# Performance work log

Hardware: AMD Instinct MI355X
Metric: run time of the kernel (lower is better)

## Reference

```python
import math
import jax, jax.numpy as jnp
from jax import lax

D_MODEL = 1024
BATCH = 4
SEQ = 8192
DEPTH = 2

HEAD_DIM = 64
N_META = 16
BLOCK_Q = 128
N_PAD = BLOCK_Q - N_META
NEG = -1e30
SB_HEADS = (D_MODEL // 2) // HEAD_DIM
SB_W = SB_HEADS * HEAD_DIM
DIFF_HEADS = (D_MODEL // 2) // (2 * HEAD_DIM)
DIFF_W = DIFF_HEADS * 2 * HEAD_DIM
EVEN_IN = 3 * SB_W + 3 * DIFF_W
FOX_HEADS = (D_MODEL // 2) // HEAD_DIM
FOX_W = FOX_HEADS * HEAD_DIM
S5_CHANNELS = D_MODEL // 2
S5_GROUP = 16
S5_GROUPS = S5_CHANNELS // S5_GROUP
S5_STATE = 64
ODD_IN = 3 * FOX_W + FOX_HEADS + S5_CHANNELS
D_FF = -(-8 * D_MODEL // (3 * 256)) * 256
N_EVEN = (DEPTH + 1) // 2
N_ODD = DEPTH // 2


def rms_norm(x, g, eps=1e-6):
    xf = x.astype(jnp.float32)
    y = xf * lax.rsqrt(jnp.mean(xf * xf, axis=-1, keepdims=True) + eps)
    return (y * g.astype(jnp.float32)).astype(x.dtype)


def sweep_blocks(block_fn, n_pos):
    starts = jnp.arange(n_pos // BLOCK_Q, dtype=jnp.int32) * BLOCK_Q
    out = lax.map(block_fn, starts)
    nb, b, bq, h, dv = out.shape
    return jnp.transpose(out, (1, 0, 2, 3, 4)).reshape(b, nb * bq, h, dv)


def stick_breaking_attention(q, k, v):
    L = q.shape[1]
    scale = HEAD_DIM ** -0.5
    kpos = jnp.arange(L)

    def block(start):
        qb = lax.dynamic_slice_in_dim(q, start, BLOCK_Q, axis=1)
        qpos = start + jnp.arange(BLOCK_Q)
        logits = jnp.einsum('bqhd,bkhd->bhqk', qb, k).astype(jnp.float32) * scale
        mask = (kpos[None, :] < qpos[:, None]) & (kpos[None, :] >= N_PAD)
        log_beta = jax.nn.log_sigmoid(logits)
        log_1m = jnp.where(mask, jax.nn.log_sigmoid(-logits), 0.0)
        log_w = log_beta + lax.cumsum(log_1m, axis=3, reverse=True) - log_1m
        w = jnp.where(mask, jnp.exp(log_w), 0.0)
        return jnp.einsum('bhqk,bkhd->bqhd', w.astype(v.dtype), v)

    return sweep_blocks(block, L)


def differential_attention(q, k, v, lam):
    L = q.shape[1]
    scale = HEAD_DIM ** -0.5
    kpos = jnp.arange(L)

    def block(start):
        qb = lax.dynamic_slice_in_dim(q, start, BLOCK_Q, axis=1)
        qpos = start + jnp.arange(BLOCK_Q)
        logits = jnp.einsum('bqhcd,bkhcd->bhcqk', qb, k).astype(jnp.float32) * scale
        mask = (kpos[None, :] <= qpos[:, None]) & (kpos[None, :] >= N_PAD)
        p = jax.nn.softmax(jnp.where(mask, logits, NEG), axis=-1)
        w = p[:, :, 0] - lam * p[:, :, 1]
        return jnp.einsum('bhqk,bkhe->bqhe', w.astype(v.dtype), v)

    return sweep_blocks(block, L)


def forgetting_attention(q, k, v, log_f):
    L = q.shape[1]
    scale = HEAD_DIM ** -0.5
    kpos = jnp.arange(L)
    f_cum = jnp.transpose(jnp.cumsum(log_f, axis=1), (0, 2, 1))

    def block(start):
        qb = lax.dynamic_slice_in_dim(q, start, BLOCK_Q, axis=1)
        fq = lax.dynamic_slice_in_dim(f_cum, start, BLOCK_Q, axis=2)
        qpos = start + jnp.arange(BLOCK_Q)
        logits = (jnp.einsum('bqhd,bkhd->bhqk', qb, k).astype(jnp.float32) * scale
                  + fq[..., :, None] - f_cum[..., None, :])
        mask = (kpos[None, :] <= qpos[:, None]) & (kpos[None, :] >= N_PAD)
        p = jax.nn.softmax(jnp.where(mask, logits, NEG), axis=-1)
        return jnp.einsum('bhqk,bkhd->bqhd', p.astype(v.dtype), v)

    return sweep_blocks(block, L)


def s5_glu(u, lam_re, lam_im, log_dt, b_re, b_im, c_re, c_im, d_skip, w_glu, b_glu):
    bsz, L, _ = u.shape
    f32 = jnp.float32
    uf = u.astype(f32).reshape(bsz, L, S5_GROUPS, S5_GROUP)
    lre, lim = lam_re.astype(f32), lam_im.astype(f32)
    dt = jnp.exp(log_dt.astype(f32))[:, None]
    mag = jnp.exp(lre * dt)
    a_re, a_im = mag * jnp.cos(lim * dt), mag * jnp.sin(lim * dt)
    den = lre * lre + lim * lim
    g_re = ((a_re - 1.0) * lre + a_im * lim) / den
    g_im = (a_im * lre - (a_re - 1.0) * lim) / den
    br, bi = b_re.astype(f32), b_im.astype(f32)
    bb_re = g_re[..., None] * br - g_im[..., None] * bi
    bb_im = g_re[..., None] * bi + g_im[..., None] * br
    bu_re = jnp.einsum('blgh,gph->blgp', uf, bb_re)
    bu_im = jnp.einsum('blgh,gph->blgp', uf, bb_im)
    shape_a = (1, L, S5_GROUPS, S5_STATE)
    a_re_l = jnp.broadcast_to(a_re[None, None], shape_a)
    a_im_l = jnp.broadcast_to(a_im[None, None], shape_a)

    def combine(e1, e2):
        a1r, a1i, b1r, b1i = e1
        a2r, a2i, b2r, b2i = e2
        return (a2r * a1r - a2i * a1i, a2r * a1i + a2i * a1r,
                a2r * b1r - a2i * b1i + b2r, a2r * b1i + a2i * b1r + b2i)

    _, _, x_re, x_im = lax.associative_scan(combine, (a_re_l, a_im_l, bu_re, bu_im), axis=1)
    y = (jnp.einsum('blgp,ghp->blgh', x_re, c_re.astype(f32))
         - jnp.einsum('blgp,ghp->blgh', x_im, c_im.astype(f32))
         + d_skip.astype(f32) * uf).reshape(bsz, L, S5_CHANNELS)
    y = jax.nn.gelu(y)
    out = y * jax.nn.sigmoid(y @ w_glu.astype(f32) + b_glu.astype(f32))
    return out.astype(u.dtype)


def even_mixer(h, w_in, w_out, lam_q1, lam_k1, lam_q2, lam_k2, subln_g, lam_init):
    bsz, L, _ = h.shape
    proj = h @ w_in
    sb_q, sb_k, sb_v, df_q, df_k, df_v = jnp.split(
        proj, [SB_W, 2 * SB_W, 3 * SB_W, 3 * SB_W + DIFF_W, 3 * SB_W + 2 * DIFF_W], axis=-1)
    hd = (bsz, L, SB_HEADS, HEAD_DIM)
    sb = stick_breaking_attention(sb_q.reshape(hd), sb_k.reshape(hd), sb_v.reshape(hd))
    f32 = jnp.float32
    lam = (jnp.exp(jnp.sum(lam_q1.astype(f32) * lam_k1.astype(f32)))
           - jnp.exp(jnp.sum(lam_q2.astype(f32) * lam_k2.astype(f32))) + lam_init)
    dqk = (bsz, L, DIFF_HEADS, 2, HEAD_DIM)
    df = differential_attention(df_q.reshape(dqk), df_k.reshape(dqk),
                                df_v.reshape(bsz, L, DIFF_HEADS, 2 * HEAD_DIM), lam)
    df = rms_norm(df, subln_g) * (1.0 - lam_init)
    cat = jnp.concatenate([sb.reshape(bsz, L, SB_W), df.reshape(bsz, L, DIFF_W).astype(h.dtype)], axis=-1)
    return cat @ w_out


def odd_mixer(h, w_in, w_out, b_f, lam_re, lam_im, log_dt, b_re, b_im, c_re, c_im, d_skip, w_glu, b_glu):
    bsz, L, _ = h.shape
    proj = h @ w_in
    q, k, v, f_logit, u = jnp.split(
        proj, [FOX_W, 2 * FOX_W, 3 * FOX_W, 3 * FOX_W + FOX_HEADS], axis=-1)
    hd = (bsz, L, FOX_HEADS, HEAD_DIM)
    log_f = jax.nn.log_sigmoid(f_logit.astype(jnp.float32) + b_f.astype(jnp.float32))
    fox = forgetting_attention(q.reshape(hd), k.reshape(hd), v.reshape(hd), log_f)
    ssm = s5_glu(u, lam_re, lam_im, log_dt, b_re, b_im, c_re, c_im, d_skip, w_glu, b_glu)
    cat = jnp.concatenate([fox.reshape(bsz, L, FOX_W), ssm], axis=-1)
    return cat @ w_out


def swiglu(h, w_gate_up, w_down):
    g, u = jnp.split(h @ w_gate_up, 2, axis=-1)
    return (jax.nn.silu(g) * u) @ w_down


def setup_inputs(seed: int = 0) -> dict:
    key = jax.random.key(seed)
    ks = jax.random.split(key, 32)
    f32 = jnp.float32
    nrm = lambda k, s, sc: jax.random.normal(k, s, f32) * sc
    n_idx = jnp.arange(S5_STATE, dtype=f32)
    return {
        "x": nrm(ks[0], (BATCH, SEQ, D_MODEL), 1.0),
        "meta_tokens": nrm(ks[1], (N_META, D_MODEL), 1.0),
        "norm_mix_g": 1.0 + nrm(ks[2], (DEPTH, D_MODEL), 0.01),
        "norm_ffn_g": 1.0 + nrm(ks[3], (DEPTH, D_MODEL), 0.01),
        "final_norm_g": 1.0 + nrm(ks[4], (D_MODEL,), 0.01),
        "even_w_in": nrm(ks[5], (N_EVEN, D_MODEL, EVEN_IN), D_MODEL ** -0.5),
        "even_w_out": nrm(ks[6], (N_EVEN, SB_W + DIFF_W, D_MODEL), (SB_W + DIFF_W) ** -0.5),
        "diff_lam_q1": nrm(ks[7], (N_EVEN, HEAD_DIM), 0.1),
        "diff_lam_k1": nrm(ks[8], (N_EVEN, HEAD_DIM), 0.1),
        "diff_lam_q2": nrm(ks[9], (N_EVEN, HEAD_DIM), 0.1),
        "diff_lam_k2": nrm(ks[10], (N_EVEN, HEAD_DIM), 0.1),
        "diff_subln_g": 1.0 + nrm(ks[11], (N_EVEN, 2 * HEAD_DIM), 0.01),
        "odd_w_in": nrm(ks[12], (N_ODD, D_MODEL, ODD_IN), D_MODEL ** -0.5),
        "odd_w_out": nrm(ks[13], (N_ODD, FOX_W + S5_CHANNELS, D_MODEL), (FOX_W + S5_CHANNELS) ** -0.5),
        "fox_b_f": jax.random.uniform(ks[14], (N_ODD, FOX_HEADS), f32, 1.0, 4.0),
        "s5_lam_re": -0.5 + nrm(ks[15], (N_ODD, S5_GROUPS, S5_STATE), 0.01),
        "s5_lam_im": math.pi * n_idx + nrm(ks[16], (N_ODD, S5_GROUPS, S5_STATE), 0.01),
        "s5_log_dt": jax.random.uniform(ks[17], (N_ODD, S5_GROUPS), f32, math.log(1e-3), math.log(1e-1)),
        "s5_b_re": nrm(ks[18], (N_ODD, S5_GROUPS, S5_STATE, S5_GROUP), (2 * S5_GROUP) ** -0.5),
        "s5_b_im": nrm(ks[19], (N_ODD, S5_GROUPS, S5_STATE, S5_GROUP), (2 * S5_GROUP) ** -0.5),
        "s5_c_re": nrm(ks[20], (N_ODD, S5_GROUPS, S5_GROUP, S5_STATE), S5_STATE ** -0.5),
        "s5_c_im": nrm(ks[21], (N_ODD, S5_GROUPS, S5_GROUP, S5_STATE), S5_STATE ** -0.5),
        "s5_d": nrm(ks[22], (N_ODD, S5_GROUPS, S5_GROUP), 1.0),
        "s5_w_glu": nrm(ks[23], (N_ODD, S5_CHANNELS, S5_CHANNELS), S5_CHANNELS ** -0.5),
        "s5_b_glu": nrm(ks[24], (N_ODD, S5_CHANNELS), 0.01),
        "ffn_w_gate_up": nrm(ks[25], (DEPTH, D_MODEL, 2 * D_FF), D_MODEL ** -0.5),
        "ffn_w_down": nrm(ks[26], (DEPTH, D_FF, D_MODEL), D_FF ** -0.5),
    }


def reference(x, meta_tokens, norm_mix_g, norm_ffn_g, final_norm_g,
              even_w_in, even_w_out, diff_lam_q1, diff_lam_k1, diff_lam_q2, diff_lam_k2, diff_subln_g,
              odd_w_in, odd_w_out, fox_b_f, s5_lam_re, s5_lam_im, s5_log_dt, s5_b_re, s5_b_im,
              s5_c_re, s5_c_im, s5_d, s5_w_glu, s5_b_glu, ffn_w_gate_up, ffn_w_down):
    bsz = x.shape[0]
    pad = jnp.zeros((bsz, N_PAD, D_MODEL), x.dtype)
    meta = jnp.broadcast_to(meta_tokens[None].astype(x.dtype), (bsz, N_META, D_MODEL))
    h = jnp.concatenate([pad, meta, x], axis=1)
    L = h.shape[1]
    valid = (jnp.arange(L) >= N_PAD).astype(x.dtype)[None, :, None]
    for i in range(DEPTH):
        j = i // 2
        hn = rms_norm(h, norm_mix_g[i])
        if i % 2 == 0:
            lam_init = 0.8 - 0.6 * math.exp(-0.3 * i)
            mix = even_mixer(hn, even_w_in[j], even_w_out[j], diff_lam_q1[j], diff_lam_k1[j],
                             diff_lam_q2[j], diff_lam_k2[j], diff_subln_g[j], lam_init)
        else:
            mix = odd_mixer(hn, odd_w_in[j], odd_w_out[j], fox_b_f[j], s5_lam_re[j], s5_lam_im[j],
                            s5_log_dt[j], s5_b_re[j], s5_b_im[j], s5_c_re[j], s5_c_im[j], s5_d[j],
                            s5_w_glu[j], s5_b_glu[j])
        h = h + mix * valid
        h = h + swiglu(rms_norm(h, norm_ffn_g[i]), ffn_w_gate_up[i], ffn_w_down[i]) * valid
    h = rms_norm(h, final_norm_g)
    return h[:, BLOCK_Q:]
```

## Files before the change

kernel.hip:

```cpp
#include <hip/hip_runtime.h>
#include <hip/hip_cooperative_groups.h>
#include <cstdio>
#include <cstdint>
namespace cg = cooperative_groups;

#define LAS __attribute__((address_space(3)))
constexpr int DM = 1024, NBATCH = 4, SEQ = 8192, LP = 8448, PADR = 240, NMETA = 16, MROWS = NBATCH * LP;
constexpr int DFF = 2816, NW = 8, NTHR = 512;
constexpr float C2 = 0.125f * 1.4426950408889634f;
constexpr float LOG2E = 1.4426950408889634f;
constexpr float RMS_EPS = 1e-6f;
constexpr int LDS_BYTES = 147456;

constexpr size_t MiB = 1u << 20;
constexpr size_t WS_CTL = 0;
constexpr size_t WS_SSQ = 1 * MiB;
constexpr size_t WS_F = 2 * MiB;
constexpr size_t WS_S5A = 4 * MiB;
constexpr size_t WS_S5BB = 4 * MiB + 65536;
constexpr size_t WS_S5CT = 4 * MiB + 65536 + 262144;
constexpr size_t WS_W1F = 4 * MiB + 65536 + 262144 + 131072;
constexpr size_t WS_W0IN = 6 * MiB, WS_W0OUT = 12 * MiB, WS_WGU0 = 14 * MiB, WS_WDN0 = 25 * MiB, WS_W1IN = 31 * MiB, WS_WGLU = 35 * MiB, WS_W1OUT = 36 * MiB, WS_WGU1 = 38 * MiB, WS_WDN1 = 49 * MiB;
constexpr size_t WS_H = 56 * MiB;
constexpr size_t WS_HB = 188 * MiB;
// ... 25 lines not shown
__device__ __forceinline__ float flog2(float x) { return __builtin_amdgcn_logf(x); }
namespace pg8 {
#define PG8_LAS __attribute__((address_space(3)))
typedef unsigned short bf16_t;
typedef short bf16x8 __attribute__((ext_vector_type(8)));
typedef float f32x4 __attribute__((ext_vector_type(4)));
typedef unsigned u32x4 __attribute__((ext_vector_type(4)));
constexpr int BM = 256, BK = 64, HALF = 128, HTB = HALF * BK * 2  , STAGE_BYTES = 8 * HTB, NXCD = 8, WGM = 8;

__host__ __device__ __forceinline__ int lds_byte(int r, int c) { const int st = (r >> 4) * 2 + (c >> 5), rr = r & 15, cc = c & 31, ob = rr * 64 + cc * 2; return st * 1024 + (ob ^ (((ob >> 9) & 1) << 5)); }
__host__ __device__ __forceinline__ void stage_rc(int b, int& R, int& C) { const int st = b / 1024, sb = b % 1024, swz = sb ^ (((sb >> 9) & 1) << 5); R = (st >> 1) * 16 + swz / 64; C = (st & 1) * 32 + (swz % 64) / 2; }
__host__ __device__ __forceinline__ int perm32(int rho) { const int n = rho >> 4, i = rho & 15; return 8 * (i >> 2) + 4 * n + (i & 3); }

struct Unit { int pm, pn; };
struct Gemm { const bf16_t* A; const bf16_t* Bt; int M, N, K; };

struct StaticOrder {
    int nM, nN, nwg, G, c;
    __host__ __device__ void init(int M, int N, int G_, int c_) { nM = M / BM; nN = N / BM; nwg = nM * nN; G = G_; c = c_; }
    __host__ __device__ bool next(int i, Unit& u) const {
        const long L = (long)i * G + c; if (L >= nwg) return false;
        int wgid = (int)L; { const int q = nwg / NXCD, r = nwg % NXCD, xcd = wgid % NXCD, off = wgid / NXCD; wgid = (xcd < r ? xcd * (q + 1) : r * (q + 1) + (xcd - r) * q) + off; }
        const int nig = WGM * nN, gid = wgid / nig, fm = gid * WGM, gsz = (nM - fm) < WGM ? (nM - fm) : WGM;
        u.pm = fm + ((wgid % nig) % gsz); u.pn = (wgid % nig) / gsz; return true;
    }
    __device__ __forceinline__ void a_ready(const Unit&) const {}
    __device__ __forceinline__ void done(const Unit&) const {}
};
__device__ __forceinline__ unsigned cvt_pk_bf16(float lo, float hi) { unsigned r; asm volatile("v_cvt_pk_bf16_f32 %0, %1, %2" : "=v"(r) : "v"(lo), "v"(hi)); return r; }
typedef float f32x2 __attribute__((ext_vector_type(2)));
struct EpiScaleBf16 {
    static constexpr bool PERM = true, AFTER_DRAIN = false;
    bf16_t* O; int ldc; const float* ssq;
    __device__ __forceinline__ void operator()(const f32x4 (&acc)[2][2][4][2], const Unit& u, int wr, int wc, int fr, int fq) const {
        const int col0 = u.pn * BM + wc * 32 + 8 * fq;
#pragma unroll
        for (int ai = 0; ai < 2; ++ai)
#pragma unroll
            for (int m = 0; m < 4; ++m) {
                const int row = u.pm * BM + ai * HALF + wr * 64 + m * 16 + fr;
                const float rs = __builtin_amdgcn_rsqf(__hip_atomic_load(ssq + row, __ATOMIC_RELAXED, __HIP_MEMORY_SCOPE_AGENT) * (1.0f / 1024.0f) + 1e-6f);
                bf16_t* rowp = O + (size_t)row * ldc + col0;
#pragma unroll
                for (int bj = 0; bj < 2; ++bj) { const f32x4 v0 = acc[ai][bj][m][0] * rs, v1 = acc[ai][bj][m][1] * rs;
                    u32x4 w; w.x = cvt_pk_bf16(v0[0], v0[1]); w.y = cvt_pk_bf16(v0[2], v0[3]); w.z = cvt_pk_bf16(v1[0], v1[1]); w.w = cvt_pk_bf16(v1[2], v1[3]);
                    *(u32x4*)(rowp + bj * HALF) = w; } }
    }
// ... 170 lines not shown
                    for (int n = 0; n < 2; ++n) acc[a][b][m][n] = (f32x4){0.f, 0.f, 0.f, 0.f};
        cur = nxt; cA = nA; cB = nB; ++ui;
        if constexpr (ALIGN_EPI) { if (wr == 1) PG8_BAR; }
    }
    PG8_WAIT_V(0);
    if constexpr (!ALIGN_EPI) { if (wr == 0) PG8_BAR; }
    PG8_BAR;
    if constexpr (Epi::AFTER_DRAIN) { E.fused(acc, cur, wr, wc, fr, fq, lds, wid, lane); S.done(cur); }
#undef PG8_SA
#undef PG8_SB
#undef PG8_STAGE
#undef PG8_LDA
#undef PG8_LDB
#undef PG8_MMA
#undef PG8_WAIT_V
#undef PG8_WAIT_L
#undef PG8_BAR
#undef PG8_SCHED
}
}
namespace att {
constexpr int KROW = 144, KBUF = 64 * KROW;
constexpr int VBUF = 16384;
constexpr int L_K = 0, L_V = 2 * KBUF, L_BIAS = L_V + 2 * VBUF, L_FLAG = L_BIAS + 2 * 64 * 4, L_MISC = L_FLAG + 64, L_END = L_MISC + 64;
__device__ __forceinline__ int crow(int r, int hi) { return (r & 3) + 8 * (r >> 2) + 4 * hi; }
__device__ __forceinline__ unsigned cvtpk(float lo, float hi) { unsigned r; asm volatile("v_cvt_pk_bf16_f32 %0, %1, %2" : "=v"(r) : "v"(lo), "v"(hi)); return r; }

struct Args { const bf16_t* qkv; int pitch; int rowb; int u; int qcol, kcol, vcol; const float* F; float kmax; };

template <int MODE, int NDV, bool BIAS>
__device__ __forceinline__ void run(LAS unsigned char* lds, const Args& a, f32x16 (&o)[NDV], float& l_out) {
    int tid_l = threadIdx.x; asm volatile("" : "+v"(tid_l));
    const int tid = tid_l, lane = tid & 63, w = __builtin_amdgcn_readfirstlane(tid >> 6), r32 = lane & 31, hi = lane >> 5;
    const int qmin = 256 * a.u + 32 * w, qpos = qmin + r32;
    constexpr int NV = NDV / 2;
    bf16x8 qf[4];
    { const bf16_t* qp = a.qkv + (size_t)(a.rowb + qpos) * a.pitch + a.qcol + 8 * hi;
#pragma unroll
      for (int d0 = 0; d0 < 4; ++d0) qf[d0] = *(const bf16x8*)(qp + 16 * d0); }
    float qkb = 0.f;
    if (BIAS) { float s2 = 0.f;
#pragma unroll
        for (int d0 = 0; d0 < 4; ++d0)
#pragma unroll
            for (int j = 0; j < 8; ++j) { const float qv = bf2f((unsigned short)qf[d0][j]); s2 += qv * qv; }
        s2 += __shfl_xor(s2, 32); qkb = sqrtf(s2) * a.kmax * 1.001f + 1e-3f; }
    const int kr = tid >> 3, kc = tid & 7;
    const bf16_t* kg = a.qkv + (size_t)(a.rowb + kr) * a.pitch + a.kcol + 8 * kc;
    const unsigned klds = kr * KROW + kc * 16;
    const bf16_t* vg[NV]; unsigned vlds[NV];
#pragma unroll
    for (int j = 0; j < NV; ++j) {
        int vr, ch; if (NDV == 2) { vr = tid >> 3; ch = tid & 7; } else { vr = (tid >> 4) + 32 * j; ch = tid & 15; }
        vg[j] = a.qkv + (size_t)(a.rowb + vr) * a.pitch + a.vcol + 8 * ch;
        vlds[j] = (vr >> 3) * (NDV * 512) + (ch >> 2) * 512 + (vr & 7) * 64 + (ch & 3) * 16;
    }
    const size_t tstride = (size_t)64 * a.pitch;
    float fq0 = 0.f; if (BIAS) fq0 = a.F[256 * a.u];
    const int ntile = 4 * a.u + 1;
#define ATT_TILE(i) ((MODE == 0 || BIAS) ? (4 * a.u + 3 - (i)) : (3 + (i)))
    u32x4 kreg, vreg[NV]; float breg = 0.f, ubn = 0.f;
#define ATT_LOAD(kt) do { kreg = *(const u32x4*)(kg + (size_t)(kt) * tstride); _Pragma("unroll") for (int j_ = 0; j_ < NV; ++j_) vreg[j_] = *(const u32x4*)(vg[j_] + (size_t)(kt) * tstride); \
        if (BIAS) { if (tid < 64) breg = (fq0 - a.F[64 * (kt) + tid]) * LOG2E; ubn = (fq0 - a.F[64 * (kt) + 63]) * LOG2E; } } while (0)
#define ATT_WRITE(b) do { *(LAS u32x4*)(lds + L_K + (b) * KBUF + klds) = kreg; _Pragma("unroll") for (int j_ = 0; j_ < NV; ++j_) *(LAS u32x4*)(lds + L_V + (b) * VBUF + vlds[j_]) = vreg[j_]; \
        if (BIAS) { if (tid < 64) *(LAS float*)(lds + L_BIAS + (b) * 256 + tid * 4) = breg; } } while (0)
#pragma unroll
    for (int c = 0; c < NDV; ++c)
#pragma unroll
        for (int r = 0; r < 16; ++r) o[c][r] = 0.f;
    float mrun = -1e30f, lrun = 0.f, carry = 0.f;
    const unsigned vlane = 64 * (4 * hi + ((lane & 15) >> 2)) + 32 * ((lane >> 4) & 1) + 8 * (lane & 3);
    ATT_LOAD(ATT_TILE(0)); ATT_WRITE(0);
    __syncthreads();
    for (int i = 0; i < ntile; ++i) {
        const int kt = ATT_TILE(i), buf = i & 1;
        if (i + 1 < ntile) ATT_LOAD(ATT_TILE(i + 1));
        const int tlo = 64 * kt;
        const bool skip = (MODE == 0) ? (tlo >= qmin + 31) : (tlo > qmin + 31);
        if (!skip) {
            const bool needmask = (kt == 3) || ((MODE == 0) ? (tlo + 63 >= qmin) : (tlo + 63 > qmin));
            const LAS unsigned char* kb = lds + L_K + buf * KBUF + r32 * KROW + 16 * hi;
            f32x16 x[2];
#pragma unroll
            for (int xt = 0; xt < 2; ++xt) {
                if (BIAS) {
                    const LAS float* bp = (const LAS float*)(lds + L_BIAS + buf * 256) + 32 * xt + 4 * hi;
#pragma unroll
                    for (int g = 0; g < 4; ++g) { const f32x4 bv = *(const LAS f32x4*)(bp + 8 * g); x[xt][4 * g] = bv[0]; x[xt][4 * g + 1] = bv[1]; x[xt][4 * g + 2] = bv[2]; x[xt][4 * g + 3] = bv[3]; }
                } else {
#pragma unroll
                    for (int r = 0; r < 16; ++r) x[xt][r] = 0.f;
                }
#pragma unroll
                for (int d0 = 0; d0 < 4; ++d0) { const bf16x8 kf = *(const LAS bf16x8*)(kb + xt * 32 * KROW + 32 * d0); x[xt] = __builtin_amdgcn_mfma_f32_32x32x16_bf16(kf, qf[d0], x[xt], 0, 0, 0); }
            }
            unsigned pk[4][4];
            if (MODE == 1) {
                if (needmask) {
#pragma unroll
                    for (int xt = 0; xt < 2; ++xt)
#pragma unroll
                        for (int r = 0; r < 16; ++r) { const int kvp = tlo + 32 * xt + crow(r, hi); if (kvp > qpos || kvp < PADR) x[xt][r] = -1e30f; }
                }
                float mx = x[0][0];
#pragma unroll
                for (int r = 1; r < 16; ++r) mx = fmaxf(mx, x[0][r]);
#pragma unroll
                for (int r = 0; r < 16; ++r) mx = fmaxf(mx, x[1][r]);
                mx = fmaxf(mx, __shfl_xor(mx, 32));
                const float mnew = fmaxf(mrun, mx), alpha = fexp2(mrun - mnew); mrun = mnew;
                float ps = 0.f;
#pragma unroll
                for (int xt = 0; xt < 2; ++xt)
#pragma unroll
                    for (int r = 0; r < 16; ++r) { const float pv = fexp2(x[xt][r] - mnew); x[xt][r] = pv; ps += pv; }
                lrun = lrun * alpha + ps;
                if (__any(alpha != 1.0f)) {
#pragma unroll
                    for (int c = 0; c < NDV; ++c)
// ... 11 lines not shown
                        if (needmask) { const int kvp = tlo + 32 * xt + crow(r, hi); valid = (kvp < qpos) && (kvp >= PADR); }
                        lm[r] = valid ? -sp : 0.f;
                        x[xt][r] = valid ? (z - sp) : -1e30f;
                    }
#pragma unroll
                    for (int g = 0; g < 4; ++g) { G[g] = (lm[4 * g] + lm[4 * g + 1]) + (lm[4 * g + 2] + lm[4 * g + 3]); Gp[g] = __shfl_xor(G[g], 32); }
                    float runv = carry;
#pragma unroll
                    for (int g = 3; g >= 0; --g) {
                        const float g1 = hi ? G[g] : Gp[g], g0 = hi ? Gp[g] : G[g];
                        const float sg = hi ? runv : (runv + g1);
                        const float c3 = sg, c2 = c3 + lm[4 * g + 3], c1 = c2 + lm[4 * g + 2], c0 = c1 + lm[4 * g + 1];
                        x[xt][4 * g + 3] = fexp2(x[xt][4 * g + 3] + c3); x[xt][4 * g + 2] = fexp2(x[xt][4 * g + 2] + c2);
                        x[xt][4 * g + 1] = fexp2(x[xt][4 * g + 1] + c1); x[xt][4 * g] = fexp2(x[xt][4 * g] + c0);
                        runv = runv + (g1 + g0);
                    }
                    carry = runv;
                }
            }
#pragma unroll
            for (int ks = 0; ks < 4; ++ks)
#pragma unroll
                for (int j = 0; j < 4; ++j) pk[ks][j] = cvtpk(x[ks >> 1][8 * (ks & 1) + 2 * j], x[ks >> 1][8 * (ks & 1) + 2 * j + 1]);
            const LAS unsigned char* vb = lds + L_V + buf * VBUF + vlane;
#pragma unroll
            for (int ks = 0; ks < 4; ++ks) {
                asm volatile("" ::: "memory");
                bf16x8 pb; { u32x4 t4 = {pk[ks][0], pk[ks][1], pk[ks][2], pk[ks][3]}; pb = __builtin_bit_cast(bf16x8, t4); }
#pragma unroll
                for (int c = 0; c < NDV; ++c) {
                    const v4i16_t lo = __builtin_amdgcn_ds_read_tr16_b64_v4i16((LAS v4i16_t*)(vb + (2 * ks) * (NDV * 512) + 512 * c));
                    const v4i16_t hh = __builtin_amdgcn_ds_read_tr16_b64_v4i16((LAS v4i16_t*)(vb + (2 * ks + 1) * (NDV * 512) + 512 * c));
                    const bf16x8 va = {lo[0], lo[1], lo[2], lo[3], hh[0], hh[1], hh[2], hh[3]};
                    o[c] = __builtin_amdgcn_mfma_f32_32x32x16_bf16(va, pb, o[c], 0, 0, 0);
                }
            }
        }
        if (MODE == 0) { const int ok = __all(carry < -160.0f) ? 1 : 0; if (lane == 0) *(LAS int*)(lds + L_FLAG + (buf * 8 + w) * 4) = ok; }
        if (i + 1 < ntile) ATT_WRITE(buf ^ 1);
        if (BIAS) {
            const int ok = __all(qkb + ubn - mrun < -160.0f) ? 1 : 0; if (lane == 0) *(LAS int*)(lds + L_FLAG + (buf * 8 + w) * 4) = ok;
        }
        __syncthreads();
        if (MODE == 0 || BIAS) {
            const LAS int* fl = (const LAS int*)(lds + L_FLAG + buf * 32);
            const int all = fl[0] & fl[1] & fl[2] & fl[3] & fl[4] & fl[5] & fl[6] & fl[7];
            if (all) break;
        }
    }
    __syncthreads();
    l_out = lrun + __shfl_xor(lrun, 32);
#undef ATT_TILE
#undef ATT_LOAD
#undef ATT_WRITE
}
}
struct Params { const float* in[27]; float* out; unsigned char* ws; int ph_lo, ph_hi; };

__device__ __forceinline__ float log_sigmoid_f(float x) { return -(fmaxf(-x, 0.f) + log1pf(expf(-fabsf(x)))); }
__device__ __forceinline__ float gelu_tanh_f(float x) { const float z = 0.7978845608028654f * (x + 0.044715f * x * x * x); const float t = 1.0f - 2.0f / (__expf(2.0f * z) + 1.0f); return 0.5f * x * (1.0f + t); }

__device__ __forceinline__ void map_col(int kind, int n, int& dr, float& sc) {
    sc = 1.0f; dr = n;
    if (kind == 1) { if (n < 512 || (n >= 1536 && n < 2048)) sc = C2; }
    else if (kind == 2) { if (n < 512) sc = C2; else if (n >= 1536 && n < 1544) dr = -1; else if (n >= 1544) dr = n - 8; }
    else if (kind == 3) { if (n < 2816) dr = 8 * (n >> 2) + (n & 3); else { const int j = n - 2816; dr = 8 * (j >> 2) + 4 + (j & 3); } }
}
__device__ __forceinline__ void transpose_item(const float* W, int K, int N, const float* gk, bf16_t* WT, int kind, LAS float* scr, int item, int lane) {
    const int nblk = (N + 31) / 32, kb = item / nblk, nb = item % nblk, k0 = 64 * kb, n0 = 32 * nb;
#pragma unroll 8
    for (int i = 0; i < 32; ++i) { const int kk = 2 * i + (lane >> 5), n = n0 + (lane & 31);
        float v = 0.f; if (n < N) { v = W[(size_t)(k0 + kk) * N + n]; if (gk) v *= gk[k0 + kk]; }
        scr[kk * 33 + (lane & 31)] = v; }
    asm volatile("s_waitcnt lgkmcnt(0)" ::: "memory");
    const int c = lane & 7;
#pragma unroll
    for (int j = 0; j < 4; ++j) { const int nl = (lane >> 3) + 8 * j, n = n0 + nl;
// ... 56 lines not shown
                for (int e = 0; e < 4; ++e) { sr += uv[e] * br[4 * q + e]; si += uv[e] * bi[4 * q + e]; } }
            const float nr = ar * xr - ai * xi + sr, ni = ar * xi + ai * xr + si; xr = nr; xi = ni;
            if (FINAL) { X[tt * 136 + lane] = (bf16_t)f2bf(xr); X[tt * 136 + 64 + lane] = (bf16_t)f2bf(xi); }
        }
        if (FINAL) {
            asm volatile("s_waitcnt lgkmcnt(0)" ::: "memory");
            bf16_t* Y = (bf16_t*)(ws + WS_Y);
#pragma unroll
            for (int mb = 0; mb < 2; ++mb) {
                f32x4 acc = {0.f, 0.f, 0.f, 0.f};
#pragma unroll
                for (int ks = 0; ks < 4; ++ks) { const bf16x8 af = *(const LAS bf16x8*)((const LAS unsigned char*)X + (16 * mb + (lane & 15)) * 272 + 64 * ks + 16 * (lane >> 4));
                    acc = __builtin_amdgcn_mfma_f32_16x16x32_bf16(af, cf[ks], acc, 0, 0, 0); }
#pragma unroll
                for (int i2 = 0; i2 < 4; ++i2) { const int t = 32 * sub + 16 * mb + 4 * (lane >> 4) + i2;
                    const float yv = acc[i2] + dsk * ub[t * 16 + (lane & 15)];
                    Y[((size_t)b * LP + 64 * c + t) * 512 + 16 * g + (lane & 15)] = (bf16_t)f2bf(gelu_tanh_f(yv)); }
            }
            asm volatile("s_waitcnt lgkmcnt(0)" ::: "memory");
        }
    }
    if (!FINAL) E[((size_t)(b * 132 + c) * 32 + g) * 64 + lane] = make_float2(xr, xi);
}
#ifndef REP1
#define REP1 1
#endif
#ifndef REP2
#define REP2 1
#endif
#ifndef REP4
#define REP4 1
#endif
#ifndef REP6
#define REP6 1
#endif
#ifndef REP7
#define REP7 1
#endif
#ifndef REP8
#define REP8 1
#endif
#ifndef REP9
#define REP9 1
#endif
#ifndef REP11
#define REP11 1
// ... 60 lines not shown
        }
        for (int i = blockIdx.x * NTHR + tid; i < 2048; i += G * NTHR) {
            const int g = i >> 6;
            const float lre = p.in[15][i], lim = p.in[16][i], dt = expf(p.in[17][g]);
            const float mag = expf(lre * dt), are = mag * cosf(lim * dt), aim = mag * sinf(lim * dt), den = lre * lre + lim * lim;
            const float gre = ((are - 1.0f) * lre + aim * lim) / den, gim = (aim * lre - (are - 1.0f) * lim) / den;
            float* ap = (float*)(ws + WS_S5A); ap[i] = are; ap[2048 + i] = aim;
            float* bbr = (float*)(ws + WS_S5BB); float* bbi = bbr + 2048 * 16;
            for (int h = 0; h < 16; ++h) { const float br = p.in[18][i * 16 + h], bi = p.in[19][i * 16 + h]; bbr[i * 16 + h] = gre * br - gim * bi; bbi[i * 16 + h] = gre * bi + gim * br; }
        }
        for (int i = blockIdx.x * NTHR + tid; i < 32 * 16 * 128; i += G * NTHR) {
            const int pp = i & 127, gh = i >> 7;
            const float v = (pp < 64) ? p.in[20][gh * 64 + pp] : -p.in[21][gh * 64 + (pp - 64)];
            ((bf16_t*)(ws + WS_S5CT))[i] = (bf16_t)f2bf(v);
        }
        for (int i = blockIdx.x * NTHR + tid; i < 8 * 1024; i += G * NTHR) {
            const int j = i >> 10, k = i & 1023;
            ((float*)(ws + WS_W1F))[i] = p.in[12][(size_t)k * 2056 + 1536 + j] * p.in[2][1024 + k];
        }
    }
    SEAM(0);

    for (int rep = 0; rep < (IN(1) ? REP1 : 0); ++rep) {
        pg8::Gemm g{HB, (const bf16_t*)(ws + WS_W0IN), MROWS, 3072, 1024}; pg8::StaticOrder S; S.init(MROWS, 3072, G, (int)blockIdx.x);
        pg8::EpiScaleBf16 E{QKV, 3072, ssq};
        pg8::gemm_phase<pg8::EpiScaleBf16, pg8::StaticOrder, true, true>(lds, g, S, E);
    }
    SEAM(1);

    for (int rep = 0; rep < (IN(2) ? REP2 : 0); ++rep) {
        float lam;
        { const float a1 = wave_sum(p.in[7][lane] * p.in[8][lane]), a2 = wave_sum(p.in[9][lane] * p.in[10][lane]); lam = expf(a1) - expf(a2) + 0.2f; }
        constexpr int NDIFF = 16 * 33, NSB = 32 * 33;
        LAS int* misc = (LAS int*)(lds + att::L_MISC);
        for (;;) {
            if (tid == 0) misc[0] = (int)atomicAdd(ctl + rep, 1u);
            __syncthreads();
            const int idx = misc[0];
            __syncthreads();
            if (idx >= NDIFF + NSB) break;
            if (idx < NDIFF) {
#ifndef NO_DIFF
                const int u = 32 - idx / 16, bh = idx % 16, b = bh >> 2, hd = bh & 3;
                const int r32 = lane & 31, hi = lane >> 5;
                f32x4* st = (f32x4*)(STASH + ((size_t)blockIdx.x * NTHR + tid) * 64);
#pragma unroll 1
                for (int comp = 0; comp < 2; ++comp) {
                    att::Args a{QKV, 3072, b * LP, u, 1536 + hd * 128 + comp * 64, 2048 + hd * 128 + comp * 64, 2560 + hd * 128, nullptr, 0.f};
                    f32x16 o[4]; float l;
                    att::run<1, 4, false>(lds, a, o, l);
                    const float inv = 1.0f / l;
                    if (comp == 0) {
#pragma unroll
                        for (int c = 0; c < 4; ++c)
#pragma unroll
                            for (int g4 = 0; g4 < 4; ++g4) st[c * 4 + g4] = (f32x4){o[c][4 * g4] * inv, o[c][4 * g4 + 1] * inv, o[c][4 * g4 + 2] * inv, o[c][4 * g4 + 3] * inv};
                    } else {
                        float ss = 0.f;
#pragma unroll
                        for (int c = 0; c < 4; ++c)
#pragma unroll
                            for (int g4 = 0; g4 < 4; ++g4) { const f32x4 sv = st[c * 4 + g4];
// ... 12 lines not shown
                    }
                }
#endif
            } else {
#ifndef NO_SB
                const int i2 = idx - NDIFF, u = 32 - i2 / 32, bh = i2 % 32, b = bh >> 3, h = bh & 7;
                const int r32 = lane & 31, hi = lane >> 5;
                att::Args a{QKV, 3072, b * LP, u, h * 64, 512 + h * 64, 1024 + h * 64, nullptr, 0.f};
                f32x16 o[2]; float l;
                att::run<0, 2, false>(lds, a, o, l);
                bf16_t* op = CAT + (size_t)(b * LP + 256 * u + 32 * wave + r32) * DM + h * 64;
#pragma unroll
                for (int c = 0; c < 2; ++c)
#pragma unroll
                    for (int g4 = 0; g4 < 4; ++g4) { const int dv = 32 * c + 8 * g4 + 4 * hi;
                        u32x2 w; w.x = pk2(o[c][4 * g4], o[c][4 * g4 + 1]); w.y = pk2(o[c][4 * g4 + 2], o[c][4 * g4 + 3]); *(u32x2*)(op + dv) = w; }
#endif
            }
        }
    }
    SEAM(2);

    if (IN(3)) {
        pg8::Gemm g{CAT, (const bf16_t*)(ws + WS_W0OUT), MROWS, 1024, 1024}; pg8::StaticOrder S; S.init(MROWS, 1024, G, (int)blockIdx.x);
        pg8::EpiResid E{H, HB, ssq + MROWS};
        pg8::gemm_phase<pg8::EpiResid, pg8::StaticOrder, true, true>(lds, g, S, E);
    }
    SEAM(3);
    for (int rep = 0; rep < (IN(4) ? REP4 : 0); ++rep) {
        pg8::Gemm g{HB, (const bf16_t*)(ws + WS_WGU0), MROWS, 5632, 1024}; pg8::StaticOrder S; S.init(MROWS, 5632, G, (int)blockIdx.x);
        pg8::EpiSwiGLU E{QKV, ssq + MROWS};
        pg8::gemm_phase<pg8::EpiSwiGLU, pg8::StaticOrder, true, true>(lds, g, S, E);
    }
    SEAM(4);
    if (IN(5)) {
        pg8::Gemm g{QKV, (const bf16_t*)(ws + WS_WDN0), MROWS, 1024, 2816}; pg8::StaticOrder S; S.init(MROWS, 1024, G, (int)blockIdx.x);
        pg8::EpiResid E{H, HB, ssq + 2 * MROWS};
        pg8::gemm_phase<pg8::EpiResid, pg8::StaticOrder, true, true>(lds, g, S, E);
    }
    SEAM(5);
    for (int rep = 0; rep < (IN(6) ? REP6 : 0); ++rep) {
        {
            pg8::Gemm g{HB, (const bf16_t*)(ws + WS_W1IN), MROWS, 2048, 1024}; pg8::StaticOrder S; S.init(MROWS, 2048, G, (int)blockIdx.x);
            pg8::EpiScaleBf16 E{QKV, 2048, ssq + 2 * MROWS};
            pg8::gemm_phase<pg8::EpiScaleBf16, pg8::StaticOrder, true, true>(lds, g, S, E);
        }
        const float* w1f = (const float*)(ws + WS_W1F);
        for (int row = gw; row < MROWS; row += NGW) {
            const int b = row / LP, pos = row % LP;
            f32x4 v[4];
#pragma unroll
            for (int j = 0; j < 4; ++j) v[j] = ((const f32x4*)(H + (size_t)row * DM))[lane + 64 * j];
            const float rs = rsqrtf(ssq[2 * MROWS + row] * (1.0f / 1024.0f) + RMS_EPS);
            float mine = 0.f;
#pragma unroll
            for (int hh = 0; hh < 8; ++hh) {
                float d = 0.f;
#pragma unroll
                for (int j = 0; j < 4; ++j) { const f32x4 wv = ((const f32x4*)(w1f + hh * 1024))[lane + 64 * j]; d += (v[j][0] * wv[0] + v[j][1] * wv[1]) + (v[j][2] * wv[2] + v[j][3] * wv[3]); }
                d = wave_sum(d);
                if (lane == hh) mine = d;
            }
            if (lane < 8) Fb[((size_t)b * 8 + lane) * LP + pos] = log_sigmoid_f(mine * rs + p.in[14][lane]);
        }
    }
    SEAM(6);
    for (int rep = 0; rep < (IN(7) ? REP7 : 0); ++rep) {
        LAS float* sc = (LAS float*)lds;
        for (int chain = blockIdx.x; chain < (rep == 0 ? 32 : 0); chain += G) {
// ... 32 lines not shown
        LAS int* misc = (LAS int*)(lds + att::L_MISC);
        for (;;) {
            if (tid == 0) misc[0] = (int)atomicAdd(ctl + 64 + rep, 1u);
            __syncthreads();
            const int idx = misc[0];
            __syncthreads();
            if (idx >= NFOX) break;
            const int u = 32 - idx / 32, bh = idx % 32, b = bh >> 3, h = bh & 7;
            const int r32 = lane & 31, hi = lane >> 5;
            att::Args a{QKV, 2048, b * LP, u, h * 64, 512 + h * 64, 1024 + h * 64, Fb + (size_t)bh * LP, sqrtf(((const float*)(ws + WS_CTL + 4096))[bh])};
            f32x16 o[2]; float l;
            att::run<1, 2, true>(lds, a, o, l);
            const float inv = 1.0f / l;
            bf16_t* op = CAT + (size_t)(b * LP + 256 * u + 32 * wave + r32) * DM + h * 64;
#pragma unroll
            for (int c = 0; c < 2; ++c)
#pragma unroll
                for (int g4 = 0; g4 < 4; ++g4) { const int dv = 32 * c + 8 * g4 + 4 * hi;
                    u32x2 w; w.x = pk2(o[c][4 * g4] * inv, o[c][4 * g4 + 1] * inv); w.y = pk2(o[c][4 * g4 + 2] * inv, o[c][4 * g4 + 3] * inv); *(u32x2*)(op + dv) = w; }
        }
    }
    SEAM(8);
    for (int rep = 0; rep < (IN(9) ? REP9 : 0); ++rep) {
        pg8::Gemm g{(const bf16_t*)(ws + WS_Y), (const bf16_t*)(ws + WS_WGLU), MROWS, 512, 512}; pg8::StaticOrder S; S.init(MROWS, 512, G, (int)blockIdx.x);
        pg8::EpiGLU E{(const bf16_t*)(ws + WS_Y), p.in[24], CAT};
        pg8::gemm_phase<pg8::EpiGLU, pg8::StaticOrder, true, true>(lds, g, S, E);
    }
    SEAM(9);
    if (IN(10)) {
        pg8::Gemm g{CAT, (const bf16_t*)(ws + WS_W1OUT), MROWS, 1024, 1024}; pg8::StaticOrder S; S.init(MROWS, 1024, G, (int)blockIdx.x);
        pg8::EpiResid E{H, HB, ssq + 3 * MROWS};
        pg8::gemm_phase<pg8::EpiResid, pg8::StaticOrder, true, true>(lds, g, S, E);
    }
    SEAM(10);
    for (int rep = 0; rep < (IN(11) ? REP11 : 0); ++rep) {
        pg8::Gemm g{HB, (const bf16_t*)(ws + WS_WGU1), MROWS, 5632, 1024}; pg8::StaticOrder S; S.init(MROWS, 5632, G, (int)blockIdx.x);
        pg8::EpiSwiGLU E{QKV, ssq + 3 * MROWS};
        pg8::gemm_phase<pg8::EpiSwiGLU, pg8::StaticOrder, true, true>(lds, g, S, E);
    }
    SEAM(11);
    if (IN(12)) {
        pg8::Gemm g{QKV, (const bf16_t*)(ws + WS_WDN1), MROWS, 1024, 2816}; pg8::StaticOrder S; S.init(MROWS, 1024, G, (int)blockIdx.x);
        pg8::EpiResid E{H, HB, nullptr};
        pg8::gemm_phase<pg8::EpiResid, pg8::StaticOrder, true, true>(lds, g, S, E);
    }
    SEAM(12);
    if (IN(13)) {
        const float* fg = p.in[4];
        for (int r = gw; r < NBATCH * SEQ; r += NGW) {
            const int b = r / SEQ, t = r % SEQ; const size_t row = (size_t)b * LP + 256 + t;
            f32x4 v[4]; float s = 0.f;
#pragma unroll
            for (int j = 0; j < 4; ++j) { v[j] = ((const f32x4*)(H + row * DM))[lane + 64 * j]; s += (v[j][0] * v[j][0] + v[j][1] * v[j][1]) + (v[j][2] * v[j][2] + v[j][3] * v[j][3]); }
            const float rs = rsqrtf(wave_sum(s) * (1.0f / 1024.0f) + RMS_EPS);
#pragma unroll
            for (int j = 0; j < 4; ++j) { const f32x4 gv = ((const f32x4*)fg)[lane + 64 * j]; ((f32x4*)(p.out + (size_t)r * DM))[lane + 64 * j] = v[j] * rs * gv; }
        }
    }
#undef IN
#undef SEAM
}

#ifndef N_LAUNCH_MODE
#define N_LAUNCH_MODE 1
#endif
// ... 26 lines not shown
```

Baseline: 3.810 ms.

## Skip pad rows in GEMMs, compute meta rows once, pipeline attention PV across waves

The GEMM tile ordering now covers only real-token blocks and remaps block indices so the leading pad/meta 256-row blocks are skipped. The 16 meta rows, which are identical across batches, are computed once by a small MFMA task and broadcast to all batches, and pad rows in QKV are zeroed explicitly. Separately, the attention loop gains a third V buffer so that waves 4-7 defer their PV MFMA to the next iteration, staggering work across waves. The risks are correctness of the block remap (pm shift by pm>>5) and the extra LDS and register pressure from the deferred PV path.

```diff
diff --git a/kernel.hip b/kernel.hip
--- a/kernel.hip
+++ b/kernel.hip
@@ -71,7 +71,9 @@
         const long L = (long)i * G + c; if (L >= nwg) return false;
         int wgid = (int)L; { const int q = nwg / NXCD, r = nwg % NXCD, xcd = wgid % NXCD, off = wgid / NXCD; wgid = (xcd < r ? xcd * (q + 1) : r * (q + 1) + (xcd - r) * q) + off; }
         const int nig = WGM * nN, gid = wgid / nig, fm = gid * WGM, gsz = (nM - fm) < WGM ? (nM - fm) : WGM;
-        u.pm = fm + ((wgid % nig) % gsz); u.pn = (wgid % nig) / gsz; return true;
+        u.pm = fm + ((wgid % nig) % gsz); u.pn = (wgid % nig) / gsz;
+        u.pm = u.pm + (u.pm >> 5) + 1;
+        return true;
     }
     __device__ __forceinline__ void a_ready(const Unit&) const {}
     __device__ __forceinline__ void done(const Unit&) const {}
@@ -288,7 +290,7 @@
 namespace att {
 constexpr int KROW = 144, KBUF = 64 * KROW;
 constexpr int VBUF = 16384;
-constexpr int L_K = 0, L_V = 2 * KBUF, L_BIAS = L_V + 2 * VBUF, L_FLAG = L_BIAS + 2 * 64 * 4, L_MISC = L_FLAG + 64, L_END = L_MISC + 64;
+constexpr int L_K = 0, L_V = 2 * KBUF, L_BIAS = L_V + 3 * VBUF, L_FLAG = L_BIAS + 2 * 64 * 4, L_MISC = L_FLAG + 64, L_END = L_MISC + 64;
 __device__ __forceinline__ int crow(int r, int hi) { return (r & 3) + 8 * (r >> 2) + 4 * hi; }
 __device__ __forceinline__ unsigned cvtpk(float lo, float hi) { unsigned r; asm volatile("v_cvt_pk_bf16_f32 %0, %1, %2" : "=v"(r) : "v"(lo), "v"(hi)); return r; }
 
@@ -328,7 +330,7 @@
     u32x4 kreg, vreg[NV]; float breg = 0.f, ubn = 0.f;
 #define ATT_LOAD(kt) do { kreg = *(const u32x4*)(kg + (size_t)(kt) * tstride); _Pragma("unroll") for (int j_ = 0; j_ < NV; ++j_) vreg[j_] = *(const u32x4*)(vg[j_] + (size_t)(kt) * tstride); \
         if (BIAS) { if (tid < 64) breg = (fq0 - a.F[64 * (kt) + tid]) * LOG2E; ubn = (fq0 - a.F[64 * (kt) + 63]) * LOG2E; } } while (0)
-#define ATT_WRITE(b) do { *(LAS u32x4*)(lds + L_K + (b) * KBUF + klds) = kreg; _Pragma("unroll") for (int j_ = 0; j_ < NV; ++j_) *(LAS u32x4*)(lds + L_V + (b) * VBUF + vlds[j_]) = vreg[j_]; \
+#define ATT_WRITE(b, vs_) do { *(LAS u32x4*)(lds + L_K + (b) * KBUF + klds) = kreg; _Pragma("unroll") for (int j_ = 0; j_ < NV; ++j_) *(LAS u32x4*)(lds + L_V + (vs_) * VBUF + vlds[j_]) = vreg[j_]; \
         if (BIAS) { if (tid < 64) *(LAS float*)(lds + L_BIAS + (b) * 256 + tid * 4) = breg; } } while (0)
 #pragma unroll
     for (int c = 0; c < NDV; ++c)
@@ -336,11 +338,28 @@
         for (int r = 0; r < 16; ++r) o[c][r] = 0.f;
     float mrun = -1e30f, lrun = 0.f, carry = 0.f;
     const unsigned vlane = 64 * (4 * hi + ((lane & 15) >> 2)) + 32 * ((lane >> 4) & 1) + 8 * (lane & 3);
-    ATT_LOAD(ATT_TILE(0)); ATT_WRITE(0);
+    ATT_LOAD(ATT_TILE(0)); ATT_WRITE(0, 0);
+    asm volatile("" :: "v"(qf[0]), "v"(qf[1]), "v"(qf[2]), "v"(qf[3]));
     __syncthreads();
+    unsigned pk[4][4];
+#pragma unroll
+    for (int a_ = 0; a_ < 4; ++a_)
+#pragma unroll
+        for (int b_ = 0; b_ < 4; ++b_) pk[a_][b_] = 0u;
+    bool pend = false; int vsp = 0, vs = 0;
+#define ATT_PV(VS_) do { const LAS unsigned char* vb = lds + L_V + (VS_) * VBUF + vlane; \
+        _Pragma("unroll") for (int ks = 0; ks < 4; ++ks) { asm volatile("" ::: "memory"); \
+            bf16x8 pb; { u32x4 t4 = {pk[ks][0], pk[ks][1], pk[ks][2], pk[ks][3]}; pb = __builtin_bit_cast(bf16x8, t4); } \
+            _Pragma("unroll") for (int c = 0; c < NDV; ++c) { \
+                const v4i16_t lo = __builtin_amdgcn_ds_read_tr16_b64_v4i16((LAS v4i16_t*)(vb + (2 * ks) * (NDV * 512) + 512 * c)); \
+                const v4i16_t hh = __builtin_amdgcn_ds_read_tr16_b64_v4i16((LAS v4i16_t*)(vb + (2 * ks + 1) * (NDV * 512) + 512 * c)); \
+                const bf16x8 va = {lo[0], lo[1], lo[2], lo[3], hh[0], hh[1], hh[2], hh[3]}; \
+                o[c] = __builtin_amdgcn_mfma_f32_32x32x16_bf16(va, pb, o[c], 0, 0, 0); } } } while (0)
     for (int i = 0; i < ntile; ++i) {
         const int kt = ATT_TILE(i), buf = i & 1;
+        vs = i % 3;
         if (i + 1 < ntile) ATT_LOAD(ATT_TILE(i + 1));
+        if (w >= 4) { if (pend) ATT_PV(vsp); }
         const int tlo = 64 * kt;
         const bool skip = (MODE == 0) ? (tlo >= qmin + 31) : (tlo > qmin + 31);
         if (!skip) {
@@ -360,7 +379,6 @@
 #pragma unroll
                 for (int d0 = 0; d0 < 4; ++d0) { const bf16x8 kf = *(const LAS bf16x8*)(kb + xt * 32 * KROW + 32 * d0); x[xt] = __builtin_amdgcn_mfma_f32_32x32x16_bf16(kf, qf[d0], x[xt], 0, 0, 0); }
             }
-            unsigned pk[4][4];
             if (MODE == 1) {
                 if (needmask) {
 #pragma unroll
@@ -418,22 +436,11 @@
             for (int ks = 0; ks < 4; ++ks)
 #pragma unroll
                 for (int j = 0; j < 4; ++j) pk[ks][j] = cvtpk(x[ks >> 1][8 * (ks & 1) + 2 * j], x[ks >> 1][8 * (ks & 1) + 2 * j + 1]);
-            const LAS unsigned char* vb = lds + L_V + buf * VBUF + vlane;
-#pragma unroll
-            for (int ks = 0; ks < 4; ++ks) {
-                asm volatile("" ::: "memory");
-                bf16x8 pb; { u32x4 t4 = {pk[ks][0], pk[ks][1], pk[ks][2], pk[ks][3]}; pb = __builtin_bit_cast(bf16x8, t4); }
-#pragma unroll
-                for (int c = 0; c < NDV; ++c) {
-                    const v4i16_t lo = __builtin_amdgcn_ds_read_tr16_b64_v4i16((LAS v4i16_t*)(vb + (2 * ks) * (NDV * 512) + 512 * c));
-                    const v4i16_t hh = __builtin_amdgcn_ds_read_tr16_b64_v4i16((LAS v4i16_t*)(vb + (2 * ks + 1) * (NDV * 512) + 512 * c));
-                    const bf16x8 va = {lo[0], lo[1], lo[2], lo[3], hh[0], hh[1], hh[2], hh[3]};
-                    o[c] = __builtin_amdgcn_mfma_f32_32x32x16_bf16(va, pb, o[c], 0, 0, 0);
-                }
-            }
-        }
+            if (w < 4) ATT_PV(vs);
+        }
+        pend = !skip; vsp = vs;
         if (MODE == 0) { const int ok = __all(carry < -160.0f) ? 1 : 0; if (lane == 0) *(LAS int*)(lds + L_FLAG + (buf * 8 + w) * 4) = ok; }
-        if (i + 1 < ntile) ATT_WRITE(buf ^ 1);
+        if (i + 1 < ntile) ATT_WRITE(buf ^ 1, (i + 1) % 3);
         if (BIAS) {
             const int ok = __all(qkb + ubn - mrun < -160.0f) ? 1 : 0; if (lane == 0) *(LAS int*)(lds + L_FLAG + (buf * 8 + w) * 4) = ok;
         }
@@ -444,11 +451,13 @@
             if (all) break;
         }
     }
+    if (w >= 4) { if (pend) ATT_PV(vsp); }
     __syncthreads();
     l_out = lrun + __shfl_xor(lrun, 32);
 #undef ATT_TILE
 #undef ATT_LOAD
 #undef ATT_WRITE
+#undef ATT_PV
 }
 }
 struct Params { const float* in[27]; float* out; unsigned char* ws; int ph_lo, ph_hi; };
@@ -551,6 +560,43 @@
     }
     if (!FINAL) E[((size_t)(b * 132 + c) * 32 + g) * 64 + lane] = make_float2(xr, xi);
 }
+
+__device__ __forceinline__ f32x4 meta_mm(const bf16_t* X, int ldx, const bf16_t* Wt, int K, int n0, int lane) {
+    const bf16_t* ap = X + (size_t)(PADR + (lane & 15)) * ldx + 8 * (lane >> 4);
+    const bf16_t* bp = Wt + (size_t)(n0 + (lane & 15)) * K + 8 * (lane >> 4);
+    f32x4 acc = {0.f, 0.f, 0.f, 0.f};
+#pragma unroll 8
+    for (int k = 0; k < K; k += 32) { const bf16x8 a = *(const bf16x8*)(ap + k), b = *(const bf16x8*)(bp + k); acc = __builtin_amdgcn_mfma_f32_16x16x32_bf16(a, b, acc, 0, 0, 0); }
+    return acc;
+}
+template <int KIND>
+__device__ __forceinline__ void meta_task(const bf16_t* X, int ldx, const bf16_t* Wt, int K, int n0, int lane, bf16_t* O, int ldc, const float* ssq_in, float* H, bf16_t* HB, float* ssq_out) {
+    const f32x4 acc = meta_mm(X, ldx, Wt, K, n0, lane);
+    const int c = n0 + (lane & 15);
+#pragma unroll
+    for (int i = 0; i < 4; ++i) {
+        const int r = PADR + 4 * (lane >> 4) + i;
+        if (KIND == 0) {
+            const float rs = rsqrtf(ssq_in[r] * (1.0f / 1024.0f) + RMS_EPS);
+            const bf16_t v = (bf16_t)f2bf(acc[i] * rs);
+#pragma unroll
+            for (int b = 0; b < NBATCH; ++b) O[(size_t)(b * LP + r) * ldc + c] = v;
+        } else if (KIND == 1) {
+            const float hv = H[(size_t)r * DM + c] + acc[i];
+            float ss = hv * hv; ss += __shfl_xor(ss, 1); ss += __shfl_xor(ss, 2); ss += __shfl_xor(ss, 4); ss += __shfl_xor(ss, 8);
+#pragma unroll
+            for (int b = 0; b < NBATCH; ++b) { H[(size_t)(b * LP + r) * DM + c] = hv; HB[(size_t)(b * LP + r) * DM + c] = (bf16_t)f2bf(hv); if ((lane & 15) == 0 && ssq_out) atomicAdd(ssq_out + b * LP + r, ss); }
+        } else {
+            const float rs = rsqrtf(ssq_in[r] * (1.0f / 1024.0f) + RMS_EPS);
+            const float v = acc[i] * rs, up = __shfl_xor(v, 4);
+            if ((c & 4) == 0) O[(size_t)r * DFF + ((c >> 3) << 2) + (c & 3)] = (bf16_t)f2bf(v / (1.0f + __expf(-v)) * up);
+        }
+    }
+}
+__device__ __forceinline__ void zero_pad_rows(bf16_t* B, int pitch, int gw, int NGW, int lane) {
+    for (int r = gw; r < NBATCH * PADR; r += NGW) { u32x4* rp = (u32x4*)(B + (size_t)((r / PADR) * LP + (r % PADR)) * pitch);
+        for (int j = lane; j < pitch / 8; j += 64) rp[j] = (u32x4){0u, 0u, 0u, 0u}; }
+}
 #ifndef REP1
 #define REP1 1
 #endif
@@ -657,9 +703,11 @@
     SEAM(0);
 
     for (int rep = 0; rep < (IN(1) ? REP1 : 0); ++rep) {
-        pg8::Gemm g{HB, (const bf16_t*)(ws + WS_W0IN), MROWS, 3072, 1024}; pg8::StaticOrder S; S.init(MROWS, 3072, G, (int)blockIdx.x);
+        pg8::Gemm g{HB, (const bf16_t*)(ws + WS_W0IN), MROWS, 3072, 1024}; pg8::StaticOrder S; S.init(NBATCH * SEQ, 3072, G, (int)blockIdx.x);
         pg8::EpiScaleBf16 E{QKV, 3072, ssq};
         pg8::gemm_phase<pg8::EpiScaleBf16, pg8::StaticOrder, true, true>(lds, g, S, E);
+        if (rep == 0) { zero_pad_rows(QKV, 3072, gw, NGW, lane);
+            for (int t = gw; t < 3072 / 16; t += NGW) meta_task<0>(HB, DM, (const bf16_t*)(ws + WS_W0IN), 1024, 16 * t, lane, QKV, 3072, ssq, nullptr, nullptr, nullptr); }
     }
     SEAM(1);
 
@@ -671,8 +719,14 @@
         for (;;) {
             if (tid == 0) misc[0] = (int)atomicAdd(ctl + rep, 1u);
             __syncthreads();
-            const int idx = misc[0];
+            int idx = misc[0];
             __syncthreads();
+#ifdef REP2_DIFF_ONLY
+            if (rep > 0 && idx >= NDIFF) break;
+#endif
+#ifdef REP2_SB_ONLY
+            if (rep > 0) idx += NDIFF;
+#endif
             if (idx >= NDIFF + NSB) break;
             if (idx < NDIFF) {
 #ifndef NO_DIFF
@@ -731,29 +785,34 @@
     SEAM(2);
 
     if (IN(3)) {
-        pg8::Gemm g{CAT, (const bf16_t*)(ws + WS_W0OUT), MROWS, 1024, 1024}; pg8::StaticOrder S; S.init(MROWS, 1024, G, (int)blockIdx.x);
+        pg8::Gemm g{CAT, (const bf16_t*)(ws + WS_W0OUT), MROWS, 1024, 1024}; pg8::StaticOrder S; S.init(NBATCH * SEQ, 1024, G, (int)blockIdx.x);
         pg8::EpiResid E{H, HB, ssq + MROWS};
         pg8::gemm_phase<pg8::EpiResid, pg8::StaticOrder, true, true>(lds, g, S, E);
+        for (int t = gw; t < 1024 / 16; t += NGW) meta_task<1>(CAT, DM, (const bf16_t*)(ws + WS_W0OUT), 1024, 16 * t, lane, nullptr, 0, nullptr, H, HB, ssq + MROWS);
     }
     SEAM(3);
     for (int rep = 0; rep < (IN(4) ? REP4 : 0); ++rep) {
-        pg8::Gemm g{HB, (const bf16_t*)(ws + WS_WGU0), MROWS, 5632, 1024}; pg8::StaticOrder S; S.init(MROWS, 5632, G, (int)blockIdx.x);
+        pg8::Gemm g{HB, (const bf16_t*)(ws + WS_WGU0), MROWS, 5632, 1024}; pg8::StaticOrder S; S.init(NBATCH * SEQ, 5632, G, (int)blockIdx.x);
         pg8::EpiSwiGLU E{QKV, ssq + MROWS};
         pg8::gemm_phase<pg8::EpiSwiGLU, pg8::StaticOrder, true, true>(lds, g, S, E);
+        if (rep == 0) for (int t = gw; t < 5632 / 16; t += NGW) meta_task<2>(HB, DM, (const bf16_t*)(ws + WS_WGU0), 1024, 16 * t, lane, QKV, 0, ssq + MROWS, nullptr, nullptr, nullptr);
     }
     SEAM(4);
     if (IN(5)) {
-        pg8::Gemm g{QKV, (const bf16_t*)(ws + WS_WDN0), MROWS, 1024, 2816}; pg8::StaticOrder S; S.init(MROWS, 1024, G, (int)blockIdx.x);
+        pg8::Gemm g{QKV, (const bf16_t*)(ws + WS_WDN0), MROWS, 1024, 2816}; pg8::StaticOrder S; S.init(NBATCH * SEQ, 1024, G, (int)blockIdx.x);
         pg8::EpiResid E{H, HB, ssq + 2 * MROWS};
         pg8::gemm_phase<pg8::EpiResid, pg8::StaticOrder, true, true>(lds, g, S, E);
+        for (int t = gw; t < 1024 / 16; t += NGW) meta_task<1>(QKV, DFF, (const bf16_t*)(ws + WS_WDN0), DFF, 16 * t, lane, nullptr, 0, nullptr, H, HB, ssq + 2 * MROWS);
     }
     SEAM(5);
     for (int rep = 0; rep < (IN(6) ? REP6 : 0); ++rep) {
         {
-            pg8::Gemm g{HB, (const bf16_t*)(ws + WS_W1IN), MROWS, 2048, 1024}; pg8::StaticOrder S; S.init(MROWS, 2048, G, (int)blockIdx.x);
+            pg8::Gemm g{HB, (const bf16_t*)(ws + WS_W1IN), MROWS, 2048, 1024}; pg8::StaticOrder S; S.init(NBATCH * SEQ, 2048, G, (int)blockIdx.x);
             pg8::EpiScaleBf16 E{QKV, 2048, ssq + 2 * MROWS};
             pg8::gemm_phase<pg8::EpiScaleBf16, pg8::StaticOrder, true, true>(lds, g, S, E);
         }
+        if (rep == 0) { zero_pad_rows(QKV, 2048, gw, NGW, lane);
+            for (int t = gw; t < 2048 / 16; t += NGW) meta_task<0>(HB, DM, (const bf16_t*)(ws + WS_W1IN), 1024, 16 * t, lane, QKV, 2048, ssq + 2 * MROWS, nullptr, nullptr, nullptr); }
         const float* w1f = (const float*)(ws + WS_W1F);
         for (int row = gw; row < MROWS; row += NGW) {
             const int b = row / LP, pos = row % LP;
@@ -832,25 +891,25 @@
     }
     SEAM(8);
     for (int rep = 0; rep < (IN(9) ? REP9 : 0); ++rep) {
-        pg8::Gemm g{(const bf16_t*)(ws + WS_Y), (const bf16_t*)(ws + WS_WGLU), MROWS, 512, 512}; pg8::StaticOrder S; S.init(MROWS, 512, G, (int)blockIdx.x);
+        pg8::Gemm g{(const bf16_t*)(ws + WS_Y), (const bf16_t*)(ws + WS_WGLU), MROWS, 512, 512}; pg8::StaticOrder S; S.init(NBATCH * SEQ, 512, G, (int)blockIdx.x);
         pg8::EpiGLU E{(const bf16_t*)(ws + WS_Y), p.in[24], CAT};
         pg8::gemm_phase<pg8::EpiGLU, pg8::StaticOrder, true, true>(lds, g, S, E);
     }
     SEAM(9);
     if (IN(10)) {
-        pg8::Gemm g{CAT, (const bf16_t*)(ws + WS_W1OUT), MROWS, 1024, 1024}; pg8::StaticOrder S; S.init(MROWS, 1024, G, (int)blockIdx.x);
+        pg8::Gemm g{CAT, (const bf16_t*)(ws + WS_W1OUT), MROWS, 1024, 1024}; pg8::StaticOrder S; S.init(NBATCH * SEQ, 1024, G, (int)blockIdx.x);
         pg8::EpiResid E{H, HB, ssq + 3 * MROWS};
         pg8::gemm_phase<pg8::EpiResid, pg8::StaticOrder, true, true>(lds, g, S, E);
     }
     SEAM(10);
     for (int rep = 0; rep < (IN(11) ? REP11 : 0); ++rep) {
-        pg8::Gemm g{HB, (const bf16_t*)(ws + WS_WGU1), MROWS, 5632, 1024}; pg8::StaticOrder S; S.init(MROWS, 5632, G, (int)blockIdx.x);
+        pg8::Gemm g{HB, (const bf16_t*)(ws + WS_WGU1), MROWS, 5632, 1024}; pg8::StaticOrder S; S.init(NBATCH * SEQ, 5632, G, (int)blockIdx.x);
         pg8::EpiSwiGLU E{QKV, ssq + 3 * MROWS};
         pg8::gemm_phase<pg8::EpiSwiGLU, pg8::StaticOrder, true, true>(lds, g, S, E);
     }
     SEAM(11);
     if (IN(12)) {
-        pg8::Gemm g{QKV, (const bf16_t*)(ws + WS_WDN1), MROWS, 1024, 2816}; pg8::StaticOrder S; S.init(MROWS, 1024, G, (int)blockIdx.x);
+        pg8::Gemm g{QKV, (const bf16_t*)(ws + WS_WDN1), MROWS, 1024, 2816}; pg8::StaticOrder S; S.init(NBATCH * SEQ, 1024, G, (int)blockIdx.x);
         pg8::EpiResid E{H, HB, nullptr};
         pg8::gemm_phase<pg8::EpiResid, pg8::StaticOrder, true, true>(lds, g, S, E);
     }
```

After: 3.608 ms. 1.06x faster.
